# Kernel tuning notes

Measured on AMD Instinct MI355X. Metric: run time of the kernel, lower is better.

## Reference

```python
"""Hybrid bidirectional encoder trunk: DEPTH layers of parallel head groups.

Each layer: h = RMSNorm(x); one combined input projection h @ w_in is split into
three branches (bidirectional S5 state-space group, 2-D neighbourhood attention,
LongNet-style dilated sliding-window attention), each with its own SiLU gate path.
The gated branch outputs are concatenated over head groups and passed through a
single output projection, then added to the residual. A final RMSNorm follows.

Inputs:  x (BATCH, SEQ, D_MODEL) float32 plus per-layer parameters (leading DEPTH axis)
         and one T5 relative-position bias table shared by all layers.
Output:  (BATCH, SEQ, D_MODEL)
"""
import jax, jax.numpy as jnp
from jax import lax
import numpy as np

D_MODEL = 1024
BATCH = 4
SEQ = 4096
DEPTH = 2

HEAD_DIM = 64
W_SSM = 512
W_NA = 512
W_DIL = 512
MIX_WIDTH = W_SSM + W_NA + W_DIL
SSM_GROUP = 16
SSM_GROUPS = W_SSM // SSM_GROUP
SSM_STATE = 64
N_DIRS = 2
NA_HEADS = W_NA // HEAD_DIM
DIL_HEADS = W_DIL // HEAD_DIM
GRID_W = 64
NA_MAX_ROWS = 8
NA_COLS = 16
DIL_PATTERNS = ((128, 1), (512, 4), (2048, 16))
DIL_PAD = 1024
Q_BLOCK = 128
T5_BUCKETS = 32
T5_MAX_DIST = 1024
DT_MIN = 1e-3
DT_MAX = 1e-1
RMS_EPS = 1e-6
NEG_INF = -1e30
IN_COLS = 2 * W_SSM + 4 * W_NA + 4 * W_DIL
SPLIT_SIZES = (W_SSM, W_SSM, W_NA, W_NA, W_NA, W_NA, W_DIL, W_DIL, W_DIL, W_DIL)


def rmsnorm(x, g):
    xf = x.astype(jnp.float32)
    y = xf * lax.rsqrt(jnp.mean(xf * xf, axis=-1, keepdims=True) + RMS_EPS)
    return (y * g.astype(jnp.float32)).astype(x.dtype)


def _t5_bucket(rel):
    """T5 bidirectional relative-position bucket for static integer offsets (key - query)."""
    nb = T5_BUCKETS // 2
    max_exact = nb // 2
    n = np.abs(rel)
    large = max_exact + (np.log(np.maximum(n, 1) / max_exact) / np.log(T5_MAX_DIST / max_exact)
                         * (nb - max_exact)).astype(np.int32)
    large = np.minimum(large, nb - 1)
    return (np.where(rel > 0, nb, 0) + np.where(n < max_exact, n, large)).astype(np.int32)


def _ssm_combine(left, right):
    a_l, b_l = left
    a_r, b_r = right
    return a_r * a_l, a_r * b_l + b_r


def ssm_branch(xa, lam_re, lam_im, log_dt, b_re, b_im, c_re, c_im, d_skip, glu_w, glu_b):
    """Bidirectional S5: groups of 16 channels drive a 64-dim complex diagonal state (MIMO)."""
    f32 = jnp.float32
    bsz, s, _ = xa.shape
    u = xa.astype(f32).reshape(bsz, s, SSM_GROUPS, SSM_GROUP)
    y = d_skip.astype(f32).reshape(SSM_GROUPS, SSM_GROUP) * u
    for direction in range(N_DIRS):
        lam = lax.complex(lam_re[direction].astype(f32), lam_im[direction].astype(f32))
        dt = jnp.exp(log_dt[direction].astype(f32))[:, None]
        lam_bar = jnp.exp(lam * dt)
        b = lax.complex(b_re[direction].astype(f32), b_im[direction].astype(f32))
        b_bar = ((lam_bar - 1.0) / lam)[..., None] * b
        bu = jnp.einsum('gpc,bsgc->bsgp', b_bar, u)
        decay = jnp.broadcast_to(lam_bar, bu.shape)
        _, h = lax.associative_scan(_ssm_combine, (decay, bu), axis=1, reverse=(direction == 1))
        c = lax.complex(c_re[direction].astype(f32), c_im[direction].astype(f32))
        y = y + jnp.einsum('gcp,bsgp->bsgc', c, h).real
    y = y.reshape(bsz, s, W_SSM)
    g = jax.nn.gelu(y)
    out = g * jax.nn.sigmoid(g @ glu_w.astype(f32) + glu_b.astype(f32))
    return out.astype(xa.dtype)


def na_branch(q, k, v, rpb):
    """2-D neighbourhood attention over the (ROWS, GRID_W) token grid, window wr x NA_COLS."""
    bsz, s, _ = q.shape
    rows = s // GRID_W
    wr = min(NA_MAX_ROWS, rows)

    def heads(t):
        return t.reshape(bsz, rows, GRID_W, NA_HEADS, HEAD_DIM).transpose(0, 3, 1, 2, 4)

    q5 = heads(q) * (HEAD_DIM ** -0.5)
    k5 = heads(k)
    v5 = heads(v)
    j = np.arange(GRID_W)
    col_start = np.clip(j - NA_COLS // 2, 0, GRID_W - NA_COLS)
    col_idx = col_start[:, None] + np.arange(NA_COLS)[None, :]
    col_rel = col_idx - j[:, None] + (NA_COLS - 1)
    rpb_cols = rpb[:, :, col_rel]

    def row_fn(r):
        rs = jnp.clip(r - wr // 2, 0, rows - wr)
        qr = lax.dynamic_index_in_dim(q5, r, axis=2, keepdims=False)
        kr = lax.dynamic_slice_in_dim(k5, rs, wr, axis=2)[:, :, :, col_idx]
        vr = lax.dynamic_slice_in_dim(v5, rs, wr, axis=2)[:, :, :, col_idx]
        row_rel = rs + jnp.arange(wr) - r + (NA_MAX_ROWS - 1)
        bias = jnp.take(rpb_cols, row_rel, axis=1).transpose(0, 2, 1, 3)
        logits = jnp.einsum('bhjd,bhrjcd->bhjrc', qr, kr).astype(jnp.float32) + bias.astype(jnp.float32)
        p = jax.nn.softmax(logits.reshape(bsz, NA_HEADS, GRID_W, wr * NA_COLS), axis=-1)
        p = p.reshape(logits.shape).astype(v.dtype)
        return jnp.einsum('bhjrc,bhrjcd->bhjd', p, vr)

    out = lax.map(row_fn, jnp.arange(rows))
    return out.transpose(1, 0, 3, 2, 4).reshape(bsz, s, W_NA)


def dilated_branch(q, k, v, t5_bias):
    """Centred dilated sliding-window attention, patterns merged by softmax denominators."""
    bsz, s, _ = q.shape

    def heads(t):
        return t.reshape(bsz, s, DIL_HEADS, HEAD_DIM).transpose(0, 2, 1, 3)

    pad = ((0, 0), (0, 0), (DIL_PAD, DIL_PAD), (0, 0))
    qh = heads(q) * (HEAD_DIM ** -0.5)
    kp = jnp.pad(heads(k), pad)
    vp = jnp.pad(heads(v), pad)
    qi = np.arange(Q_BLOCK)
    patterns = []
    for w, d in DIL_PATTERNS:
        half = (w // 2) // d
        steps = np.arange(-half, half + 1)
        rel = d * steps
        bias = t5_bias[_t5_bucket(rel)].T
        idx = qi[:, None] + d * (steps + half)[None, :]
        patterns.append((d, half, rel, idx, bias))

    def block_fn(s0):
        qb = lax.dynamic_slice_in_dim(qh, s0, Q_BLOCK, axis=2)
        lses, outs = [], []
        for d, half, rel, idx, bias in patterns:
            seg_len = Q_BLOCK + 2 * half * d
            start = s0 + DIL_PAD - half * d
            kg = lax.dynamic_slice_in_dim(kp, start, seg_len, axis=2)[:, :, idx]
            vg = lax.dynamic_slice_in_dim(vp, start, seg_len, axis=2)[:, :, idx]
            logits = jnp.einsum('bhqd,bhqkd->bhqk', qb, kg).astype(jnp.float32) + bias[:, None, :].astype(jnp.float32)
            pos = s0 + qi[:, None] + rel[None, :]
            logits = jnp.where((pos >= 0) & (pos < s), logits, NEG_INF)
            m = jnp.max(logits, axis=-1, keepdims=True)
            p = jnp.exp(logits - m)
            den = jnp.sum(p, axis=-1, keepdims=True)
            outs.append(jnp.einsum('bhqk,bhqkd->bhqd', p, vg.astype(jnp.float32)) / den)
            lses.append(m + jnp.log(den))
        wts = jax.nn.softmax(jnp.stack(lses), axis=0)
        return jnp.sum(wts * jnp.stack(outs), axis=0).astype(q.dtype)

    out = lax.map(block_fn, jnp.arange(s // Q_BLOCK) * Q_BLOCK)
    return out.transpose(1, 0, 3, 2, 4).reshape(bsz, s, W_DIL)


def setup_inputs(seed: int = 0) -> dict:
    key = jax.random.key(seed)
    ks = jax.random.split(key, 20)
    f32 = jnp.float32
    G, P, C = SSM_GROUPS, SSM_STATE, SSM_GROUP
    nrm = lambda k, shape, sc: jax.random.normal(k, shape, f32) * sc
    lam_im_base = jnp.pi * jnp.arange(P, dtype=f32)
    return {
        "x": nrm(ks[0], (BATCH, SEQ, D_MODEL), 1.0),
        "norm_g": 1.0 + nrm(ks[1], (DEPTH, D_MODEL), 0.02),
        "w_in": nrm(ks[2], (DEPTH, D_MODEL, IN_COLS), D_MODEL ** -0.5),
        "w_out": nrm(ks[3], (DEPTH, MIX_WIDTH, D_MODEL), MIX_WIDTH ** -0.5),
        "ssm_lam_re": -0.5 + nrm(ks[4], (DEPTH, N_DIRS, G, P), 0.01),
        "ssm_lam_im": lam_im_base + nrm(ks[5], (DEPTH, N_DIRS, G, P), 0.01),
        "ssm_log_dt": jax.random.uniform(ks[6], (DEPTH, N_DIRS, G), f32, np.log(DT_MIN), np.log(DT_MAX)),
        "ssm_b_re": nrm(ks[7], (DEPTH, N_DIRS, G, P, C), (2 * C) ** -0.5),
        "ssm_b_im": nrm(ks[8], (DEPTH, N_DIRS, G, P, C), (2 * C) ** -0.5),
        "ssm_c_re": nrm(ks[9], (DEPTH, N_DIRS, G, C, P), P ** -0.5),
        "ssm_c_im": nrm(ks[10], (DEPTH, N_DIRS, G, C, P), P ** -0.5),
        "ssm_d": nrm(ks[11], (DEPTH, W_SSM), 1.0),
        "glu_w": nrm(ks[12], (DEPTH, W_SSM, W_SSM), W_SSM ** -0.5),
        "glu_b": nrm(ks[13], (DEPTH, W_SSM), 0.01),
        "na_rpb": nrm(ks[14], (DEPTH, NA_HEADS, 2 * NA_MAX_ROWS - 1, 2 * NA_COLS - 1), 0.1),
        "t5_bias": nrm(ks[15], (T5_BUCKETS, DIL_HEADS), 0.1),
        "final_g": 1.0 + nrm(ks[16], (D_MODEL,), 0.02),
    }


def reference(x, norm_g, w_in, w_out, ssm_lam_re, ssm_lam_im, ssm_log_dt, ssm_b_re, ssm_b_im,
              ssm_c_re, ssm_c_im, ssm_d, glu_w, glu_b, na_rpb, t5_bias, final_g):
    split_points = [int(v) for v in np.cumsum(SPLIT_SIZES)[:-1]]
    for l in range(DEPTH):
        h = rmsnorm(x, norm_g[l])
        proj = h @ w_in[l]
        xa, za, qb, kb, vb, zb, qc, kc, vc, zc = jnp.split(proj, split_points, axis=-1)
        ya = ssm_branch(xa, ssm_lam_re[l], ssm_lam_im[l], ssm_log_dt[l], ssm_b_re[l], ssm_b_im[l],
                        ssm_c_re[l], ssm_c_im[l], ssm_d[l], glu_w[l], glu_b[l]) * jax.nn.silu(za)
        yb = na_branch(qb, kb, vb, na_rpb[l]) * jax.nn.silu(zb)
        yc = dilated_branch(qc, kc, vc, t5_bias) * jax.nn.silu(zc)
        x = x + jnp.concatenate([ya, yb, yc], axis=-1) @ w_out[l]
    return rmsnorm(x, final_g)
```

## Files before the change

kernel.hip:

```cpp
#include <hip/hip_runtime.h>
#include <cstdio>
#include <cstdint>
#include <cmath>

typedef unsigned short bf16_t;

constexpr int NB = 4, SEQ = 4096, DM = 1024, NTOK = NB * SEQ, DEPTH = 2;
constexpr int IN_COLS = 5120, MIXW = 1536;
constexpr float RMS_EPS = 1e-6f;
constexpr int LCH = 16;
constexpr int NCHUNK = SEQ / LCH;
constexpr int NCHUNK_TOT = NB * NCHUNK;
constexpr int PLD = 4608;
constexpr int PC_ZA = 0, PC_QB = 512, PC_QC = 1024, PC_KB = 1536, PC_VB = 2048, PC_ZB = 2560, PC_KC = 3072, PC_VC = 3584, PC_ZC = 4096;
__host__ __device__ __forceinline__ int inproj_src_col(int n) {
    if (n < 512) return n;
    const int pc = n - 512, s = pc >> 9;
    const int seg = (s == 0) ? 1 : (s == 1) ? 2 : (s == 2) ? 6 : (s == 3) ? 3 : (s == 4) ? 4 : (s == 5) ? 5 : (s == 6) ? 7 : (s == 7) ? 8 : 9;
    return seg * 512 + (pc & 511);
}

constexpr size_t OFF_CTL = 0;
constexpr size_t OFF_SS = 1u << 20;
constexpr size_t OFF_PROJ = 2u << 20;
// ... 548 lines not shown
    const bf16x8 bq0 = *(const bf16x8*)qp, bq1 = *(const bf16x8*)(qp + 32);
    const int col = w0 - j + 32, c4 = col & 3;
    const float* tb = rpbs + (((size_t)c4 * 8 + h) * 15 + (rs - r + 7)) * 64 + (col - c4) + 4 * g;
    const int kc0 = w0 + 4 * g - cs;
    State st; st.m = MFLOOR; st.l = 0.f;
#pragma unroll
    for (int mt = 0; mt < 4; ++mt) st.acc[mt] = (f32x4){0.f, 0.f, 0.f, 0.f};
    Bias bs; bs.b0 = *(const f32x4*)tb; bs.b1 = *(const f32x4*)(tb + 16);
    __syncthreads();
    const int kbase = (rs - Rb) * 32;
    const LdsBases Bn = lds_bases(Kimg, Vimg, kbase + q, kbase + 4 * g + qq, lane);
    QF qf; qf.q0 = bq0; qf.q1 = bq1;
    auto mk = [=](f32x4& t0, f32x4& t1) {
#pragma unroll
        for (int x = 0; x < 4; ++x) { if ((unsigned)(kc0 + x) >= 16u) t0[x] = NEG; if ((unsigned)(kc0 + 16 + x) >= 16u) t1[x] = NEG; } };
#pragma unroll 2
    for (int ks = 0; ks < 8; ++ks) {
        Bias nb = bs; if (ks + 1 < 8) { const float* tp = tb + (ks + 1) * 64; nb.b0 = *(const f32x4*)tp; nb.b1 = *(const f32x4*)(tp + 16); }
        lds_step(st, qf, Bn, ks * 4096, bs, mk);
        bs = nb;
    }
    finish(st, dry ? dry + (((size_t)bt * 8 + wave) * 16 + q) * 64 : pb_ + tq * PLD + PC_QB + h * 64, pb_ + tq * PLD + PC_ZB + h * 64, lane);
    __syncthreads();
}

template <class PF>
__device__ __forceinline__ void stage_keys(bf16_t* pb_, int h, int kcol, int vcol, int nkeys, PF posfn, LAS char* Kimg, LAS char* Vimg, int lane, int wave) {
    const int kl = lane >> 3, c = lane & 7;
    for (int ii = wave; ii < nkeys / 8; ii += 8) {
        const int key = 8 * ii + kl; int pos = posfn(key); pos = pos < 0 ? 0 : (pos > SEQ - 1 ? SEQ - 1 : pos);
        const bf16_t* row = pb_ + (size_t)pos * PLD + h * 64;
        __builtin_amdgcn_global_load_lds((const unsigned*)(row + kcol + ((c ^ fK(key)) * 8)), (LAS unsigned*)(Kimg + ii * 1024), 16, 0, 0);
        __builtin_amdgcn_global_load_lds((const unsigned*)(row + vcol + ((c ^ fV(key)) * 8)), (LAS unsigned*)(Vimg + ii * 1024), 16, 0, 0);
    }
}
template <int VAR = 0>
__device__ __forceinline__ void dil_block_task(bf16_t* proj, const float* tbl, int bt, LAS char* lds, int wave, bf16_t* dry) {
    int lane = hw_lane();
    const int qb = bt & 15, h = (bt >> 4) & 7, b = bt >> 7;
    const int q = lane & 15, g = lane >> 4, qq = q >> 2;
    const int q0 = qb * 256;
    const int ra = 4 * (wave >> 1) + (wave & 1), rb = ra + 2;
    bf16_t* pb_ = proj + (size_t)b * SEQ * PLD;
    LAS char* Kimg = lds; LAS char* Vimg = lds + DIL_IMG;
    if (VAR != 4) stage_keys(pb_, h, PC_KC, PC_VC, 400, [&](int k) { return q0 - 64 + k; }, Kimg, Vimg, lane, wave);
    QF qa, qbf;
    { const bf16_t* qp = pb_ + (size_t)(q0 + ra + 16 * q) * PLD + PC_QC + h * 64 + g * 8; qa.q0 = *(const bf16x8*)qp; qa.q1 = *(const bf16x8*)(qp + 32);
      qp += 2 * PLD; qbf.q0 = *(const bf16x8*)qp; qbf.q1 = *(const bf16x8*)(qp + 32); }
    State sa, sb; sa.m = MFLOOR; sa.l = 0.f; sb.m = MFLOOR; sb.l = 0.f;
#pragma unroll
    for (int mt = 0; mt < 4; ++mt) { sa.acc[mt] = (f32x4){0.f, 0.f, 0.f, 0.f}; sb.acc[mt] = (f32x4){0.f, 0.f, 0.f, 0.f}; }
    const unsigned to2 = (unsigned)((h * 3 + 2) * TBW + TBOFF + 4 * g - 16 * q);
    __syncthreads();
    {
        const bool needm = (q0 - 64 < 0) || (q0 + 15 + 383 - 64 > SEQ - 1);
        const LdsBases Ba = lds_bases(Kimg, Vimg, ra + q, ra + 4 * g + qq, lane), Bb = lds_bases(Kimg, Vimg, rb + q, rb + 4 * g + qq, lane);
#pragma unroll 2
        for (int ks = 0; ks < (VAR == 3 ? 0 : 12); ++ks) {
            Bias bs; bs.b0 = *(const f32x4*)(tbl + (to2 + (unsigned)(ks * 32))); bs.b1 = *(const f32x4*)(tbl + (to2 + (unsigned)(ks * 32 + 16)));
            const int u0 = ks * 32;
            auto mk = [&](int pk) { return [=](f32x4& t0, f32x4& t1) { if (needm) {
#pragma unroll
                for (int x = 0; x < 4; ++x) { if ((unsigned)(pk + x) >= (unsigned)SEQ) t0[x] = NEG; if ((unsigned)(pk + 16 + x) >= (unsigned)SEQ) t1[x] = NEG; } } }; };
            lds_step(sa, qa, Ba, ks * 4096, bs, mk(q0 + ra + u0 - 64 + 4 * g));
            lds_step(sb, qbf, Bb, ks * 4096, bs, mk(q0 + rb + u0 - 64 + 4 * g));
        }
    }
    __syncthreads();
    asm volatile("" : "+v"(lane));
#pragma unroll 1
    for (int t = 0; t < (VAR == 2 ? 0 : 2); ++t) {
        const int q = lane & 15, g = lane >> 4, qq = q >> 2;
        const unsigned to1 = (unsigned)((h * 3 + 1) * TBW + TBOFF + 4 * g - 4 * q);
        const int c0 = 2 * t;
        if (VAR != 4) stage_keys(pb_, h, PC_KC, PC_VC, 392, [&](int k) { const int cl = k >= 196 ? 1 : 0; return q0 - 256 + c0 + cl + 4 * (k - 196 * cl); }, Kimg, Vimg, lane, wave);
        const int r = t == 0 ? ra : rb, cl = r & 1, kb = cl * 196 + (r >> 2);
        const bool needm = (q0 - 256 < 0) || (q0 + 15 + 4 * 127 > SEQ - 1);
        const LdsBases Bc = lds_bases(Kimg, Vimg, kb + q, kb + 4 * g + qq, lane);
        __syncthreads();
#pragma unroll 2
        for (int ks = 0; ks < 6; ++ks) {
            Bias bs; bs.b0 = *(const f32x4*)(tbl + (to1 + (unsigned)(ks * 32))); bs.b1 = *(const f32x4*)(tbl + (to1 + (unsigned)(ks * 32 + 16)));
            const int u0 = ks * 32;
            const int pk = q0 + r + 4 * (u0 - 64 + 4 * g);
            auto mk = [=](f32x4& t0, f32x4& t1) { if (needm) {
#pragma unroll
                for (int x = 0; x < 4; ++x) { if ((unsigned)(pk + 4 * x) >= (unsigned)SEQ) t0[x] = NEG; if ((unsigned)(pk + 4 * (16 + x)) >= (unsigned)SEQ) t1[x] = NEG; } } };
            if (t == 0) lds_step(sa, qa, Bc, ks * 4096, bs, mk);
            else        lds_step(sb, qbf, Bc, ks * 4096, bs, mk);
        }
        __syncthreads();
    }
    lane = hw_lane();
    {
    const int q = lane & 15, g = lane >> 4, qq = q >> 2;
    LAS char* wbuf = lds + wave * 16384;
    const char* kbase = (const char*)(pb_ + PC_KC + h * 64); const char* vbase = (const char*)(pb_ + PC_VC + h * 64);
    const int kl = lane >> 3, c = lane & 7;
    const unsigned to0 = (unsigned)(T5TB_F + (h * 4 + (q & 3)) * TBW + TBOFF + 4 * g - (q & ~3));
    struct RowStage { u32x4 k[4], v[4]; };
#pragma unroll 1
    for (int t = 0; t < (VAR == 1 ? 0 : 2); ++t) {
        const int qr = q0 + (t == 0 ? ra : rb);
        auto issue = [&](int ks, RowStage& s, Bias& bsn) {
            const int pbase = qr + 16 * (ks * 32 - 64);
#pragma unroll
            for (int i = 0; i < 4; ++i) { int pos = pbase + 16 * (8 * i + kl); pos = pos < 0 ? 0 : (pos > SEQ - 1 ? SEQ - 1 : pos);
                const unsigned off = (unsigned)pos * (unsigned)(PLD * 2) + (unsigned)c * 16u;
                s.k[i] = *(const u32x4*)(kbase + off); s.v[i] = *(const u32x4*)(vbase + off); }
            bsn.b0 = *(const f32x4*)(tbl + (to0 + (unsigned)(ks * 32))); bsn.b1 = *(const f32x4*)(tbl + (to0 + (unsigned)(ks * 32 + 16)));
        };
        auto compute = [&](int ks, const RowStage& s, const Bias& bsn, State& st, const QF& qf) {
            LAS char* Kw = wbuf + (ks & 1) * 8192; LAS char* Vw = Kw + 4096;
#pragma unroll
            for (int i = 0; i < 4; ++i) { const int key = 8 * i + kl;
                *(LAS u32x4*)(Kw + key * 128 + ((c ^ fK(key)) * 16)) = s.k[i]; *(LAS u32x4*)(Vw + key * 128 + ((c ^ fV(key)) * 16)) = s.v[i]; }
            const LdsBases Bw = lds_bases(Kw, Vw, q, 4 * g + qq, lane);
            const int pbase = qr + 16 * (ks * 32 - 64); const bool needm = pbase < 0 || pbase + 31 * 16 > SEQ - 1; const int pk = pbase + 64 * g;
            lds_step(st, qf, Bw, 0, bsn, [=](f32x4& t0, f32x4& t1) { if (needm) {
#pragma unroll
                for (int x = 0; x < 4; ++x) { if ((unsigned)(pk + 16 * x) >= (unsigned)SEQ) t0[x] = NEG; if ((unsigned)(pk + 16 * (16 + x)) >= (unsigned)SEQ) t1[x] = NEG; } } });
        };
        RowStage A, B; Bias X, Y;
        issue(0, A, X); issue(1, B, Y);
        compute(0, A, X, sa, qa); issue(2, A, X); compute(1, B, Y, sa, qa); issue(3, B, Y); compute(2, A, X, sa, qa); issue(4, A, X); compute(3, B, Y, sa, qa); compute(4, A, X, sa, qa);
        { const State ts = sa; sa = sb; sb = ts; const QF tq = qa; qa = qbf; qbf = tq; }
    }
    }
    asm volatile("" : "+v"(lane));
    { const int q = lane & 15;
    finish(sa, dry ? dry + (((size_t)bt * 16 + ra) * 16 + q) * 64 : pb_ + (size_t)(q0 + ra + 16 * q) * PLD + PC_QC + h * 64, pb_ + (size_t)(q0 + ra + 16 * q) * PLD + PC_ZC + h * 64, lane);
    finish(sb, dry ? dry + (((size_t)bt * 16 + rb) * 16 + q) * 64 : pb_ + (size_t)(q0 + rb + 16 * q) * PLD + PC_QC + h * 64, pb_ + (size_t)(q0 + rb + 16 * q) * PLD + PC_ZC + h * 64, lane); }
    __syncthreads();
}
#undef LAS
}
constexpr int NWAVES = 8;
#define GAS __attribute__((address_space(1)))
#define LAS __attribute__((address_space(3)))
typedef unsigned v4u __attribute__((ext_vector_type(4)));
typedef float f32x4 __attribute__((ext_vector_type(4)));
typedef GAS unsigned gu32;
#define RLX_AGENT __ATOMIC_RELAXED, __HIP_MEMORY_SCOPE_AGENT

constexpr size_t SZ_WINT = (size_t)IN_COLS * DM * 2, SZ_WOUTT = (size_t)DM * MIXW * 2, SZ_GLUT = 512 * 512 * 2, SZ_TM = (size_t)32 * 256 * 512 * 2, SZ_MS = (size_t)32 * 256 * 256 * 2;
constexpr size_t OFF_WOUTT0 = OFF_W, OFF_WOUTT1 = OFF_WOUTT0 + SZ_WOUTT, OFF_WINT1 = OFF_WOUTT1 + SZ_WOUTT, OFF_GLUT1 = OFF_WINT1 + SZ_WINT, OFF_TM1 = OFF_GLUT1 + SZ_GLUT, OFF_MS1 = OFF_TM1 + SZ_TM;
constexpr size_t WS_NEED = OFF_MS1 + SZ_MS;
constexpr size_t DO_WINT0 = 0, DO_GLUT0 = DO_WINT0 + SZ_WINT, DO_TM0 = DO_GLUT0 + SZ_GLUT, DO_MS0 = DO_TM0 + SZ_TM;
static_assert(DO_MS0 + SZ_MS <= (size_t)NTOK * DM * 4, "layer-0 tables fit in d_out");
static_assert(WS_NEED <= (size_t)256 * 1024 * 1024, "workspace map fits 256 MiB");
constexpr size_t CTL_ZERO_BYTES = 262144;
constexpr int CW_BAR = 1024;
constexpr int CW_WORK = 256;
constexpr size_t OFF_T5TB = 524288;
constexpr size_t OFF_RPBS = OFF_T5TB + (size_t)(att::T5TB_F + att::T5S_F) * 4;
static_assert(OFF_RPBS + (size_t)att::RPBS_F * 4 <= OFF_SS, "small tables fit in the control MiB");

constexpr int RING_BYTES = 131072;
constexpr int MISC_OFF = RING_BYTES;
constexpr int LDS_BYTES = 147456;
static_assert(NWAVES * att::WAVE_LDS <= RING_BYTES && 2 * att::NA_IMG <= RING_BYTES && 2 * att::DIL_IMG <= RING_BYTES, "attention LDS");

#define XB_TMO      128
#define XB_XCNT(j)  (256  + 64 * (j))
#define XB_XSUB(j)  (1280 + 64 * (j))
#define XB_XGEN(j)  (2304 + 64 * (j))
#define XB_TOP      3328
#define XB_TOPGEN   3392
#define XCD_BAR_WORDS 3456
#define XB_SPIN_CAP (1u << 18)
__device__ __forceinline__ unsigned xb_ld(unsigned* p)              { return __hip_atomic_load(p, __ATOMIC_RELAXED, __HIP_MEMORY_SCOPE_AGENT); }
__device__ __forceinline__ unsigned xb_add(unsigned* p, unsigned v) { return __hip_atomic_fetch_add(p, v, __ATOMIC_RELAXED, __HIP_MEMORY_SCOPE_AGENT); }
__device__ __forceinline__ unsigned xb_xcc_id() { return (unsigned)__builtin_amdgcn_s_getreg((3 << 11) | 20) & 0xFu; }
#define XB_SPIN(cond, bar) do { unsigned _sp = 0; while (cond) { __builtin_amdgcn_s_sleep(1); \
    if ((++_sp & 255u) == 0u) { if (xb_ld(&(bar)[XB_TMO])) break; if (_sp > XB_SPIN_CAP) { atomicAdd(&(bar)[XB_TMO], 1u); break; } } } } while (0)
struct XcdBarrier { unsigned* bar; unsigned x; volatile LAS unsigned* st; };
__device__ __forceinline__ XcdBarrier xcd_barrier_post(unsigned* bar, volatile LAS unsigned* st, int wave_s) {
    XcdBarrier b; b.bar = bar; b.x = xb_xcc_id(); b.st = st;
    if (wave_s == 0 && hw_lane() == 0) (void)xb_add(&bar[XB_XCNT(b.x)], 1u);
    return b;
}
__device__ __forceinline__ void xcd_barrier_complete(unsigned* bar, unsigned x, unsigned& nloc, unsigned& nx) {
    const unsigned G = gridDim.x * gridDim.y * gridDim.z;
    unsigned sum, cnt, mine, sp = 0u;
    for (;;) {
        sum = 0u; cnt = 0u; mine = 0u;
#pragma unroll
        for (unsigned j = 0; j < 16; ++j) { const unsigned c = xb_ld(&bar[XB_XCNT(j)]); sum += c; cnt += (c > 0u) ? 1u : 0u; mine = (j == x) ? c : mine; }
        if (sum == G) break;
        __builtin_amdgcn_s_sleep(1);
        if ((++sp & 255u) == 0u) { if (xb_ld(&bar[XB_TMO])) break; if (sp > XB_SPIN_CAP) { atomicAdd(&bar[XB_TMO], 1u); break; } }
    }
    nloc = mine > 0u ? mine : 1u; nx = cnt > 0u ? cnt : 1u;
}
__device__ __forceinline__ void xcd_barrier(const XcdBarrier& b, int wave_s) {
    asm volatile("s_waitcnt vmcnt(0)" ::: "memory");
    __syncthreads();
    if (wave_s == 0 && hw_lane() == 0) {
        unsigned* bar = b.bar;
        __builtin_amdgcn_s_waitcnt(0);
        unsigned nloc = b.st[0], nx = b.st[1];
        if (nloc == 0u) { xcd_barrier_complete(bar, b.x, nloc, nx); b.st[0] = nloc; b.st[1] = nx; }
        const unsigned old = xb_add(&bar[XB_XSUB(b.x)], 1u);
        const unsigned gen = old / nloc;
        if (old + 1u == (gen + 1u) * nloc) {
            __builtin_amdgcn_fence(__ATOMIC_RELEASE, "agent");
            asm volatile("s_waitcnt vmcnt(0)" ::: "memory");
            const unsigned og = xb_add(&bar[XB_TOP], 1u);
            const unsigned tg = og / nx;
            if (og + 1u == (tg + 1u) * nx) xb_add(&bar[XB_TOPGEN], 1u);
            else XB_SPIN(xb_ld(&bar[XB_TOPGEN]) == tg, bar);
            __builtin_amdgcn_fence(__ATOMIC_ACQUIRE, "agent");
            xb_add(&bar[XB_XGEN(b.x)], 1u);
            asm volatile("s_waitcnt vmcnt(0)" ::: "memory");
        } else {
            XB_SPIN(xb_ld(&bar[XB_XGEN(b.x)]) == gen, bar);
            __builtin_amdgcn_fence(__ATOMIC_ACQUIRE, "agent");
            asm volatile("s_waitcnt vmcnt(0)" ::: "memory");
        }
    }
    __syncthreads();
}

struct Args { const float* in[17]; float* out; unsigned char* ws; int ph_lo, ph_hi; int li, skip; };

__device__ __forceinline__ float wave_sum(float v) {
#pragma unroll
    for (int o = 1; o < 64; o <<= 1) v += __shfl_xor(v, o);
    return v;
}
__device__ __forceinline__ unsigned pk2(float lo, float hi) { return f2bf(lo) | (f2bf(hi) << 16); }

__device__ __forceinline__ void p0_transpose_item(const float* W, int K, int Nsrc, bf16_t* WT, int k0, int n0s, int n0d, const float* kscale, LAS float* scr, int lane) {
    float tv[32];
#pragma unroll
    for (int i = 0; i < 32; ++i) { const int kk = 2 * i + (lane >> 5); tv[i] = W[(size_t)(k0 + kk) * Nsrc + n0s + (lane & 31)]; }
    const float ksc = kscale ? kscale[k0 + lane] : 1.f;
#pragma unroll
    for (int i = 0; i < 32; ++i) { const int kk = 2 * i + (lane >> 5); scr[kk * 33 + (lane & 31)] = tv[i] * __shfl(ksc, kk); }
    asm volatile("s_waitcnt lgkmcnt(0)" ::: "memory");
    const int c = lane & 7;
#pragma unroll
    for (int j = 0; j < 4; ++j) { const int n = (lane >> 3) + 8 * j; const LAS float* s = scr + (8 * c) * 33 + n;
        v4u o; o.x = pk2(s[0 * 33], s[1 * 33]); o.y = pk2(s[2 * 33], s[3 * 33]); o.z = pk2(s[4 * 33], s[5 * 33]); o.w = pk2(s[6 * 33], s[7 * 33]);
        *(v4u*)(WT + (size_t)(n0d + n) * K + k0 + 8 * c) = o; }
    asm volatile("s_waitcnt lgkmcnt(0)" ::: "memory");
}
__device__ __forceinline__ void p0_xrow(const float* xrow, bf16_t* orow, float* ssrow, int lane) {
    const f32x4* xr = (const f32x4*)xrow + lane;
    f32x4 v[4]; float s = 0.f;
#pragma unroll
    for (int j = 0; j < 4; ++j) { v[j] = xr[64 * j]; s += (v[j].x * v[j].x + v[j].y * v[j].y) + (v[j].z * v[j].z + v[j].w * v[j].w); }
    s = wave_sum(s);
    unsigned long long* o8 = (unsigned long long*)orow + lane;
#pragma unroll
    for (int j = 0; j < 4; ++j) o8[64 * j] = (unsigned long long)pk2(v[j].x, v[j].y) | ((unsigned long long)pk2(v[j].z, v[j].w) << 32);
    if (lane < 16) ssrow[lane] = lane == 0 ? s : 0.f;
}
__device__ __forceinline__ int t5_bucket_dev(int rel) {
    const int n = rel < 0 ? -rel : rel;
    const int large = 8 + (n >= 15) + (n >= 27) + (n >= 50) + (n >= 91) + (n >= 166) + (n >= 305) + (n >= 559);
    return (rel > 0 ? 16 : 0) + (n < 8 ? n : large);
}
__device__ __forceinline__ void p0_ssm_tables(const Args& a, int l, int g, int d, bf16_t* TM, bf16_t* Ms, LAS float* scr, int wave_s) {
    int tid = wave_s * 64 + hw_lane(); asm volatile("" : "+v"(tid));
    LAS float* pw = scr;
    LAS float* fc = pw + 64 * 17 * 2;
    LAS float* Cc = fc + 2 * 64 * 2;
    LAS float* Bb = Cc + 2048;
    LAS float* C2 = Bb + 2048;
    LAS float* B2 = C2 + 2048;
    LAS float* Kt = B2 + 2048;
    const float* lam_re = a.in[4]; const float* lam_im = a.in[5]; const float* log_dt = a.in[6];
    const float* b_re = a.in[7]; const float* b_im = a.in[8]; const float* c_re = a.in[9]; const float* c_im = a.in[10]; const float* dskip = a.in[11];
    const int pg = (l * 2 + d) * 32 + g, pg2 = (l * 2 + (1 - d)) * 32 + g;
    if (tid < 128) {
        const int o = tid >> 6, p = tid & 63, pgx = o == 0 ? pg : pg2;
        const float lre = lam_re[pgx * 64 + p], lim = lam_im[pgx * 64 + p], dt = expf(log_dt[pgx]);
        const float er = expf(lre * dt), lbr = er * cosf(lim * dt), lbi = er * sinf(lim * dt);
        const float nr = lbr - 1.f, ni = lbi, den = lre * lre + lim * lim;
        fc[(o * 64 + p) * 2] = (nr * lre + ni * lim) / den; fc[(o * 64 + p) * 2 + 1] = (ni * lre - nr * lim) / den;
        if (o == 0) { float wr = 1.f, wi = 0.f;
            for (int k = 0; k <= 16; ++k) { pw[(p * 17 + k) * 2] = wr; pw[(p * 17 + k) * 2 + 1] = wi; const float t = wr * lbr - wi * lbi; wi = wr * lbi + wi * lbr; wr = t; } }
    }
    __syncthreads();
    for (int i = tid; i < 1024; i += NWAVES * 64) {
        Cc[i * 2] = c_re[(size_t)pg * 1024 + i]; Cc[i * 2 + 1] = c_im[(size_t)pg * 1024 + i];
        { const int p = i >> 4; const float br = b_re[(size_t)pg * 1024 + i], bi = b_im[(size_t)pg * 1024 + i], fr = fc[p * 2], fi = fc[p * 2 + 1];
          Bb[i * 2] = fr * br - fi * bi; Bb[i * 2 + 1] = fr * bi + fi * br; }
        if (d == 0) {
            C2[i * 2] = c_re[(size_t)pg2 * 1024 + i]; C2[i * 2 + 1] = c_im[(size_t)pg2 * 1024 + i];
            const int p = i >> 4; const float br = b_re[(size_t)pg2 * 1024 + i], bi = b_im[(size_t)pg2 * 1024 + i], fr = fc[(64 + p) * 2], fi = fc[(64 + p) * 2 + 1];
            B2[i * 2] = fr * br - fi * bi; B2[i * 2 + 1] = fr * bi + fi * br; }
    }
    __syncthreads();
    {
        const int kh = tid >> 8, c = (tid >> 4) & 15, cp = tid & 15;
        float Kk[8];
#pragma unroll
        for (int k = 0; k < 8; ++k) Kk[k] = 0.f;
        float k0o = 0.f;
#pragma unroll 2
        for (int p = 0; p < 64; ++p) {
            const float Cr = Cc[(c * 64 + p) * 2], Ci = Cc[(c * 64 + p) * 2 + 1], br = Bb[(p * 16 + cp) * 2], bi = Bb[(p * 16 + cp) * 2 + 1];
            const LAS float* pwp = pw + (p * 17 + kh * 8) * 2;
#pragma unroll
            for (int k = 0; k < 8; ++k) { const float pr = pwp[2 * k], pi = pwp[2 * k + 1]; const float wr = Cr * pr - Ci * pi, wi = Cr * pi + Ci * pr; Kk[k] += wr * br - wi * bi; }
            if (d == 0 && kh == 0) k0o += C2[(c * 64 + p) * 2] * B2[(p * 16 + cp) * 2] - C2[(c * 64 + p) * 2 + 1] * B2[(p * 16 + cp) * 2 + 1];
        }
#pragma unroll
        for (int k = 0; k < 8; ++k) Kt[(kh * 8 + k) * 256 + c * 16 + cp] = Kk[k];
        if (d == 0 && kh == 0) Kt[16 * 256 + c * 16 + cp] = k0o;
    }
    __syncthreads();
    for (int idx = tid; idx < 256 * 128; idx += NWAVES * 64) {
        const int row = idx >> 7, col = (idx & 127) * 2, t = row >> 4, cc = row & 15, s_ = col >> 4, c2 = col & 15;
        const int k = d == 0 ? t - s_ : s_ - t;
        if (k < 0 || (d == 1 && k == 0)) continue;
        float v0 = Kt[k * 256 + cc * 16 + c2], v1 = Kt[k * 256 + cc * 16 + c2 + 1];
        if (k == 0) { v0 += Kt[16 * 256 + cc * 16 + c2]; v1 += Kt[16 * 256 + cc * 16 + c2 + 1];
            const float dd = dskip[l * 512 + g * 16 + cc]; if (c2 == cc) v0 += dd; if (c2 + 1 == cc) v1 += dd; }
        *(unsigned*)(TM + (size_t)row * 512 + col) = pk2(v0, v1);
    }
    {
        const int p = tid & 63, cq = tid >> 6;
#pragma unroll
        for (int h2 = 0; h2 < 2; ++h2) { const int c = cq + 8 * h2; const float Cr = Cc[(c * 64 + p) * 2], Ci = Cc[(c * 64 + p) * 2 + 1];
#pragma unroll 4
            for (int e = 1; e <= 16; ++e) { const float pr = pw[(p * 17 + e) * 2], pi = pw[(p * 17 + e) * 2 + 1]; const float wr = Cr * pr - Ci * pi, wi = Cr * pi + Ci * pr;
                const int t = d == 0 ? e - 1 : 16 - e; bf16_t* rowp = TM + (size_t)(t * 16 + c) * 512 + 256 + d * 128 + p;
                rowp[0] = (bf16_t)f2bf(wr); rowp[64] = (bf16_t)f2bf(-wi); } }
    }
    {
        const int sc = tid & 255, e = sc >> 4, cp = sc & 15, ph = tid >> 8, s_ = d == 0 ? 15 - e : e;
#pragma unroll 4
        for (int it = 0; it < 32; ++it) { const int p = ph + 2 * it; const float pr = pw[(p * 17 + e) * 2], pi = pw[(p * 17 + e) * 2 + 1], br = Bb[(p * 16 + cp) * 2], bi = Bb[(p * 16 + cp) * 2 + 1];
            Ms[(size_t)(d * 128 + p) * 256 + s_ * 16 + cp] = (bf16_t)f2bf(pr * br - pi * bi); Ms[(size_t)(d * 128 + 64 + p) * 256 + s_ * 16 + cp] = (bf16_t)f2bf(pr * bi + pi * br); }
    }
    __syncthreads();
}

constexpr int N_PHASES = 10;
__global__ void __launch_bounds__(NWAVES * 64, 2) mega_fwd(Args args) {
    extern __shared__ __attribute__((aligned(16))) unsigned char lds_raw[];
    LAS unsigned char* lds = (LAS unsigned char*)lds_raw;
    volatile LAS unsigned* MISC = (volatile LAS unsigned*)(lds + MISC_OFF);
    const int wave_s = __builtin_amdgcn_readfirstlane((int)threadIdx.x >> 6);
#define PHASE_LANES int lane = hw_lane(); asm volatile("" : "+v"(lane)); const int wave = wave_s; const int ptid = wave * 64 + lane; (void)ptid;
    const int G = gridDim.x; int vcu; { const int bx = blockIdx.x; vcu = (G % 8 == 0) ? (bx % 8) * (G / 8) + bx / 8 : bx; }
    unsigned char* ws = args.ws; unsigned char* dout = (unsigned char*)args.out;
    unsigned* ctl = (unsigned*)(ws + OFF_CTL);
    if (wave_s == 0) { const int l0 = hw_lane(); if (l0 < 32) MISC[l0] = 0u; }
    __syncthreads();
    XcdBarrier bar = xcd_barrier_post(ctl + CW_BAR + args.li * XCD_BAR_WORDS, MISC + 8, wave_s);
    const int lo = args.ph_lo, hi = args.ph_hi;
#ifndef REP_P0
#define REP_P0 1
#endif
#ifndef REP_INPROJ
#define REP_INPROJ 1
#endif
#ifndef REP_EG
#define REP_EG 1
#endif
#ifndef DRY_NA
#define DRY_NA 0
#endif
#ifndef DRY_DIL
#define DRY_DIL 0
#endif
#ifndef REP_SCAN
#define REP_SCAN 1
#endif
#ifndef REP_Y
#define REP_Y 1
#endif
#ifndef DRYVAR
#define DRYVAR 0
#endif
#ifndef CT_SKIP
#define CT_SKIP 0
#endif
#ifndef PHASE_MASK
#define PHASE_MASK 0x3ff
#endif
#define INR(k) (lo <= (k) && (k) < hi)
#define IN(k) (((PHASE_MASK >> ((k) == 9 ? 5 : (k))) & 1) && INR(k))
#define INL(j) (((PHASE_MASK >> ((j) + 1)) & 1) && INR(pb + (j)))
#define SEAM(k) do { if (INR(k) && INR((k) + 1)) xcd_barrier(bar, wave_s); } while (0)

    bf16_t* proj = (bf16_t*)(ws + OFF_PROJ); bf16_t* xag = (bf16_t*)(ws + OFF_XAG); bf16_t* xb = (bf16_t*)(ws + OFF_XB); float* Ebuf = (float*)(ws + OFF_XB);
    bf16_t* Gb = (bf16_t*)(ws + OFF_G); float* sspart = (float*)(ws + OFF_SS);
    float* rpbs = (float*)(ws + OFF_RPBS); float* t5tb = (float*)(ws + OFF_T5TB);
    const int dry = (args.skip >> 8) & 1; bf16_t* dryp = dry ? Gb : nullptr;

    if (IN(0)) for (int rep_ = 0; rep_ < REP_P0; ++rep_) {
        PHASE_LANES
        const int NTB = 128;
        for (int ti = vcu; ti < NTB; ti += G) {
            const int l = ti >> 6, g = (ti >> 1) & 31, d = ti & 1;
            bf16_t* TM = (bf16_t*)(l == 0 ? dout + DO_TM0 : ws + OFF_TM1) + (size_t)g * 256 * 512;
            bf16_t* Ms = (bf16_t*)(l == 0 ? dout + DO_MS0 : ws + OFF_MS1) + (size_t)g * 256 * 256;
            p0_ssm_tables(args, l, g, d, TM, Ms, (LAS float*)lds, wave_s);
        }
        {
            const float* rpb = args.in[14]; const float* t5 = args.in[15];
            for (int i = vcu * NWAVES * 64 + ptid; i < att::RPBS_F; i += G * NWAVES * 64) {
                const int ii = i & 63, rr = (i >> 6) % 15, h = (i / (64 * 15)) & 7, c = (i / (64 * 15 * 8)) & 3, l = i / (64 * 15 * 8 * 4); const int cr = ii + c - 17;
                rpbs[i] = (ii + c < 64 && cr >= 0 && cr <= 30) ? rpb[(((size_t)l * 8 + h) * 15 + rr) * 31 + cr] * 1.4426950408889634f : 0.f; }
            for (int i = vcu * NWAVES * 64 + ptid; i < att::T5TB_F + att::T5S_F; i += G * NWAVES * 64) {
                int h, pat, idx;
                if (i < att::T5TB_F) { idx = i % att::TBW; pat = (i / att::TBW) % 3; h = i / (3 * att::TBW); }
                else { const int i2 = i - att::T5TB_F; const int c = (i2 / att::TBW) & 3; h = i2 / (4 * att::TBW); pat = 0; idx = i2 % att::TBW - c; }
                const int w = idx - att::TBOFF; const int d = pat == 0 ? 16 : (pat == 1 ? 4 : 1);
                t5tb[i] = (idx >= 0 && w >= 0 && w <= 128) ? t5[t5_bucket_dev(d * (w - 64)) * 8 + h] * 1.4426950408889634f : att::NEG; }
        }
        {
            LAS float* scr = (LAS float*)(lds + wave * 16384);
            constexpr int I_IN = (DM / 64) * (IN_COLS / 32), I_OUT = (MIXW / 64) * (DM / 32), I_GLU = (512 / 64) * (512 / 32), I_L = I_IN + I_OUT + I_GLU, I_TOT = 2 * I_L + NTOK;
            const int NW_ALL = G * NWAVES, gw = vcu * NWAVES + wave; const bool tblk = vcu < NTB && G > NTB;
            const int NW2 = tblk ? 0 : (G - NTB) * NWAVES, gw2 = (vcu - NTB) * NWAVES + wave;
            const int P1N = G > NTB ? 9 : (I_TOT + NW_ALL - 1) / NW_ALL, I_P1 = P1N * NW_ALL < I_TOT ? P1N * NW_ALL : I_TOT;
            for (int pass = 0; pass < 2; ++pass) {
                const int i0 = pass == 0 ? gw : I_P1 + gw2, i1 = pass == 0 ? I_P1 : I_TOT, st = pass == 0 ? NW_ALL : NW2;
                if (pass == 1 && NW2 == 0) break;
                for (int it = i0; it < i1; it += st) {
                    if (it >= 2 * I_L) { const int mrow = it - 2 * I_L; p0_xrow(args.in[0] + (size_t)mrow * DM, xb + (size_t)mrow * DM, sspart + (size_t)mrow * 16, lane); continue; }
                    const int l = it / I_L; int r = it % I_L;
                    if (r < I_IN) { const int nblk = IN_COLS / 32, kb = r / nblk, nb = r % nblk;
                        p0_transpose_item(args.in[2] + (size_t)l * DM * IN_COLS, DM, IN_COLS, (bf16_t*)(l == 0 ? dout + DO_WINT0 : ws + OFF_WINT1), 64 * kb, inproj_src_col(32 * nb), 32 * nb, args.in[1] + l * DM, scr, lane); continue; }
                    r -= I_IN;
                    if (r < I_OUT) { const int nblk = DM / 32, kb = r / nblk, nb = r % nblk;
                        p0_transpose_item(args.in[3] + (size_t)l * MIXW * DM, MIXW, DM, (bf16_t*)(ws + (l == 0 ? OFF_WOUTT0 : OFF_WOUTT1)), 64 * kb, 32 * nb, 32 * nb, nullptr, scr, lane); continue; }
                    r -= I_OUT;
                    { const int nblk = 512 / 32, kb = r / nblk, nb = r % nblk;
                        p0_transpose_item(args.in[12] + (size_t)l * 512 * 512, 512, 512, (bf16_t*)(l == 0 ? dout + DO_GLUT0 : ws + OFF_GLUT1), 64 * kb, 32 * nb, 32 * nb, nullptr, scr, lane); }
                }
            }
        }
    }
    SEAM(0);

    for (int l = 0; l < DEPTH; ++l) {
        const int pb = 1 + 4 * l;
        const bf16_t* WinT = (const bf16_t*)(l == 0 ? dout + DO_WINT0 : ws + OFF_WINT1);
        const bf16_t* WoutT = (const bf16_t*)(ws + (l == 0 ? OFF_WOUTT0 : OFF_WOUTT1));
        const bf16_t* GluT = (const bf16_t*)(l == 0 ? dout + DO_GLUT0 : ws + OFF_GLUT1);
        const bf16_t* TM = (const bf16_t*)(l == 0 ? dout + DO_TM0 : ws + OFF_TM1);
        const bf16_t* Ms = (const bf16_t*)(l == 0 ? dout + DO_MS0 : ws + OFF_MS1);
        if (INL(0)) for (int rep_ = 0; rep_ < REP_INPROJ; ++rep_) {
            pg8::Gemm gm{xb, WinT, DM, DM, DM, 0, 0}; pg8::StaticOrder S; S.init(NTOK, IN_COLS, G, (int)blockIdx.x);
            pg8::EpiInProj E{sspart, proj, xag};
            pg8::gemm_phase<pg8::EpiInProj, pg8::StaticOrder>(lds, gm, S, E, wave_s);
        }
        SEAM(pb + 0);
        if (INL(1)) {
            constexpr int NCHAIN = 128;
            if (!(args.skip & 1)) for (int cid = vcu; cid < NCHAIN; cid += G) {
                const int g = cid >> 2, b = cid & 3;
                { pg8::Gemm gm{xag, Ms, 512, 256, 256, (size_t)NCHUNK_TOT * 512, (size_t)256 * 256}; pg8::OneUnit S; S.u = pg8::Unit{b, 0, g};
                  pg8::EpiE E{Ebuf};
                  pg8::gemm_phase<pg8::EpiE, pg8::OneUnit>(lds, gm, S, E, wave_s); }
                asm volatile("s_waitcnt vmcnt(0)" ::: "memory"); __syncthreads();
                {
                    PHASE_LANES
                    const float* lam_re = args.in[4]; const float* lam_im = args.in[5]; const float* log_dt = args.in[6];
                    LAS float* sx = (LAS float*)lds;
#pragma unroll 1
                    for (int d = 0; d < 2; ++d) {
                        const int p = lane, pg = (l * 2 + d) * 32 + g;
                        const float lre = lam_re[pg * 64 + p], lim = lam_im[pg * 64 + p], dt = expf(log_dt[pg]);
                        const float er = expf(lre * dt); float ar = er * cosf(lim * dt), ai = er * sinf(lim * dt);
#pragma unroll
                        for (int i = 0; i < 4; ++i) { const float t = ar * ar - ai * ai; ai = 2.f * ar * ai; ar = t; }
                        const float* Ep = Ebuf + ((size_t)g * NCHUNK_TOT + b * NCHUNK) * 256 + d * 128 + p;
                        bf16_t* Cp = xag + ((size_t)g * NCHUNK_TOT + b * NCHUNK) * 512 + 256 + d * 128 + p;
                        float er_[32], ei_[32];
#pragma unroll
                        for (int i = 0; i < 32; ++i) { const int s = wave * 32 + i, k = d == 0 ? s : NCHUNK - 1 - s; er_[i] = Ep[(size_t)k * 256]; ei_[i] = Ep[(size_t)k * 256 + 64]; }
                        float cr = 0.f, ci = 0.f;
#pragma unroll
                        for (int i = 0; i < 32; ++i) { const float xr = er_[i], xi = ei_[i]; er_[i] = cr; ei_[i] = ci; const float t = ar * cr - ai * ci + xr; ci = ar * ci + ai * cr + xi; cr = t; }
                        sx[(wave * 64 + lane) * 2] = cr; sx[(wave * 64 + lane) * 2 + 1] = ci;
                        float a32r = ar, a32i = ai;
#pragma unroll
                        for (int i = 0; i < 5; ++i) { const float t = a32r * a32r - a32i * a32i; a32i = 2.f * a32r * a32i; a32r = t; }
                        __syncthreads();
                        float inr = 0.f, ini = 0.f;
                        for (int j = 0; j < wave; ++j) { const float tr = sx[(j * 64 + lane) * 2], ti = sx[(j * 64 + lane) * 2 + 1]; const float t = a32r * inr - a32i * ini + tr; ini = a32r * ini + a32i * inr + ti; inr = t; }
                        float pr = inr, pi = ini;
#pragma unroll
                        for (int i = 0; i < 32; ++i) { const int s = wave * 32 + i, k = d == 0 ? s : NCHUNK - 1 - s;
                            Cp[(size_t)k * 512] = (bf16_t)f2bf(er_[i] + pr); Cp[(size_t)k * 512 + 64] = (bf16_t)f2bf(ei_[i] + pi);
                            const float t = ar * pr - ai * pi; pi = ar * pi + ai * pr; pr = t; }
                        __syncthreads();
                    }
                }
                asm volatile("s_waitcnt vmcnt(0)" ::: "memory"); __syncthreads();
                { pg8::Gemm gm{xag, TM, 512, 512, 512, (size_t)NCHUNK_TOT * 512, (size_t)256 * 512}; pg8::OneUnit S; S.u = pg8::Unit{b, 0, g};
                  pg8::EpiY E{Gb};
                  pg8::gemm_phase<pg8::EpiY, pg8::OneUnit>(lds, gm, S, E, wave_s); }
                __syncthreads();
            }
            {
                const float* rp = rpbs + (size_t)l * 4 * 8 * 15 * 64;
                int nNA, naB, naS, nDI, diB, diS;
                if (G == 2 * NCHAIN) {
                    if (vcu < NCHAIN) { nNA = 6; naB = vcu * 6; naS = 1; nDI = 1; diB = vcu; diS = 1; }
                    else { nNA = 2; naB = NCHAIN * 6 + (vcu - NCHAIN) * 2; naS = 1; nDI = 3; diB = NCHAIN + (vcu - NCHAIN) * 3; diS = 1; }
                } else { nNA = (1024 - vcu + G - 1) / G; naB = vcu; naS = G; nDI = (512 - vcu + G - 1) / G; diB = vcu; diS = G; }
#pragma unroll 1
                for (int i = 0; i < ((args.skip & 2) ? 0 : nNA); ++i) att::na_block_task(proj, rp, naB + i * naS, (LAS char*)lds, wave_s, dryp);
#ifdef DILVAR
                if (dry) { for (int i = 0; i < ((args.skip & 4) ? 0 : nDI); ++i) att::dil_block_task<DILVAR>(proj, t5tb, diB + i * diS, (LAS char*)lds, wave_s, dryp); } else
#endif
#pragma unroll 1
                for (int i = 0; i < ((args.skip & 4) ? 0 : nDI); ++i) att::dil_block_task(proj, t5tb, diB + i * diS, (LAS char*)lds, wave_s, dryp);
            }
        }
        SEAM(pb + 1);
        if (INL(2)) {
            pg8::Gemm gm{Gb, GluT, 512, 512, 512, 0, 0}; pg8::StaticOrder S; S.init(NTOK, 512, G, (int)blockIdx.x);
            pg8::EpiGlu E{Gb, args.in[13] + l * 512, proj, dry};
            pg8::gemm_phase<pg8::EpiGlu, pg8::StaticOrder>(lds, gm, S, E, wave_s);
        }
        SEAM(pb + 2);
        if (INL(3)) {
            pg8::Gemm gm{proj, WoutT, PLD, MIXW, MIXW, 0, 0}; pg8::StaticOrder S; S.init(NTOK, DM, G, (int)blockIdx.x);
            pg8::EpiOutProj E{l == 0 ? args.in[0] : args.out, args.out, xb, sspart, l == 0 ? 1 : 0, dry};
            pg8::gemm_phase<pg8::EpiOutProj, pg8::StaticOrder>(lds, gm, S, E, wave_s);
        }
        SEAM(pb + 3);
    }
    if (IN(9)) {
        PHASE_LANES
        const float* fg = args.in[16];
        const int gw = vcu * NWAVES + wave, NGW = G * NWAVES;
        for (int m = gw; m < NTOK; m += NGW) {
            const f32x4* sp = (const f32x4*)(sspart + (size_t)m * 16);
            const f32x4 s0 = sp[0], s1 = sp[1], s2 = sp[2], s3 = sp[3];
            const float ss = (((s0[0] + s0[1]) + (s0[2] + s0[3])) + ((s1[0] + s1[1]) + (s1[2] + s1[3]))) + (((s2[0] + s2[1]) + (s2[2] + s2[3])) + ((s3[0] + s3[1]) + (s3[2] + s3[3])));
            const float rinv = rsqrtf(ss * (1.0f / DM) + RMS_EPS);
            f32x4* xr = (f32x4*)(args.out + (size_t)m * DM) + lane;
#pragma unroll
            for (int j = 0; j < 4; ++j) { const f32x4 gv = *((const f32x4*)fg + lane + 64 * j); const f32x4 ov = xr[64 * j] * rinv * gv; if (!dry) xr[64 * j] = ov; else asm volatile("" :: "v"(ov)); }
        }
    }
#undef IN
#undef INL
#undef INR
#undef SEAM
}
#ifndef EXTRA_PLAN
#define EXTRA_PLAN
#endif
#define HOST_PLAN launch_mega(d_in, d_out, d_ws, stream, 0, N_PHASES, 0, 0); EXTRA_PLAN
static int g_grid = 0;
static void launch_mega(void* const* d_in, void* d_out, void* d_ws, hipStream_t stream, int lo, int hi, int li, int skip) {
    Args a{};
    for (int i = 0; i < 17; ++i) a.in[i] = (const float*)d_in[i];
    a.out = (float*)d_out; a.ws = (unsigned char*)d_ws; a.ph_lo = lo; a.ph_hi = hi; a.li = li; a.skip = skip;
    hipLaunchKernelGGL(mega_fwd, dim3(g_grid), dim3(NWAVES * 64), LDS_BYTES, stream, a);
    const hipError_t le = hipPeekAtLastError();
    if (le != hipSuccess) fprintf(stderr, "kernel_launch: launch failed: %s (grid %d)\n", hipGetErrorName(le), g_grid);
}
extern "C" void kernel_launch(void* const* d_in, const int* in_sizes, int n_in, void* d_out, int out_size, void* d_ws, size_t ws_size, hipStream_t stream) {
    if (g_grid == 0) {
        if (n_in != 17 || in_sizes[0] != NTOK * DM || out_size != NTOK * DM || ws_size < WS_NEED) { fprintf(stderr, "kernel_launch: unexpected shapes (n_in %d in0 %d out %d ws %zu need %zu)\n", n_in, n_in > 0 ? in_sizes[0] : -1, out_size, ws_size, (size_t)WS_NEED); g_grid = -1; return; }
        int dev = 0, cus = 0, per_cu = 0;
        if (hipGetDevice(&dev) != hipSuccess || hipDeviceGetAttribute(&cus, hipDeviceAttributeMultiprocessorCount, dev) != hipSuccess) { g_grid = -1; return; }
        if (hipFuncSetAttribute((const void*)mega_fwd, hipFuncAttributeMaxDynamicSharedMemorySize, LDS_BYTES) != hipSuccess) { fprintf(stderr, "kernel_launch: hipFuncSetAttribute failed\n"); g_grid = -1; return; }
        if (hipOccupancyMaxActiveBlocksPerMultiprocessor(&per_cu, (const void*)mega_fwd, NWAVES * 64, LDS_BYTES) != hipSuccess || per_cu < 1) { fprintf(stderr, "kernel_launch: occupancy query says %d\n", per_cu); per_cu = 1; }
        (void)hipGetLastError();
        g_grid = cus * 1;
    }
    if (g_grid < 0) return;
    (void)hipMemsetAsync((char*)d_ws + OFF_CTL, 0, CTL_ZERO_BYTES, stream);
    HOST_PLAN
}
```

Before: 958.4 us.

## Fuse GLU GEMM into scan/attention phase with per-batch completion counters

Removes the separate GLU GEMM phase and its grid-wide barrier. The GLU GEMM tiles are now run inside the attention phase by the second half of the blocks, each waiting on a per-(layer, batch) atomic counter that the SSM scan blocks bump once their Y output is written. Attention block assignment is also reshuffled so the GLU-running blocks get less NA work. This adds spin-waits and release/acquire fences, and it assumes the counter region is zeroed and that the per-batch target count of 32 is correct.

```diff
diff --git a/kernel.hip b/kernel.hip
--- a/kernel.hip
+++ b/kernel.hip
@@ -724,6 +724,7 @@
 constexpr size_t CTL_ZERO_BYTES = 262144;
 constexpr int CW_BAR = 1024;
 constexpr int CW_WORK = 256;
+constexpr int CW_YDONE = 512;
 constexpr size_t OFF_T5TB = 524288;
 constexpr size_t OFF_RPBS = OFF_T5TB + (size_t)(att::T5TB_F + att::T5S_F) * 4;
 static_assert(OFF_RPBS + (size_t)att::RPBS_F * 4 <= OFF_SS, "small tables fit in the control MiB");
@@ -912,7 +913,7 @@
     __syncthreads();
 }
 
-constexpr int N_PHASES = 10;
+constexpr int N_PHASES = 8;
 __global__ void __launch_bounds__(NWAVES * 64, 2) mega_fwd(Args args) {
     extern __shared__ __attribute__((aligned(16))) unsigned char lds_raw[];
     LAS unsigned char* lds = (LAS unsigned char*)lds_raw;
@@ -954,10 +955,10 @@
 #define CT_SKIP 0
 #endif
 #ifndef PHASE_MASK
-#define PHASE_MASK 0x3ff
+#define PHASE_MASK 0xff
 #endif
 #define INR(k) (lo <= (k) && (k) < hi)
-#define IN(k) (((PHASE_MASK >> ((k) == 9 ? 5 : (k))) & 1) && INR(k))
+#define IN(k) (((PHASE_MASK >> ((k) == 7 ? 4 : (k))) & 1) && INR(k))
 #define INL(j) (((PHASE_MASK >> ((j) + 1)) & 1) && INR(pb + (j)))
 #define SEAM(k) do { if (INR(k) && INR((k) + 1)) xcd_barrier(bar, wave_s); } while (0)
 
@@ -1014,7 +1015,7 @@
     SEAM(0);
 
     for (int l = 0; l < DEPTH; ++l) {
-        const int pb = 1 + 4 * l;
+        const int pb = 1 + 3 * l;
         const bf16_t* WinT = (const bf16_t*)(l == 0 ? dout + DO_WINT0 : ws + OFF_WINT1);
         const bf16_t* WoutT = (const bf16_t*)(ws + (l == 0 ? OFF_WOUTT0 : OFF_WOUTT1));
         const bf16_t* GluT = (const bf16_t*)(l == 0 ? dout + DO_GLUT0 : ws + OFF_GLUT1);
@@ -1072,15 +1073,20 @@
                 { pg8::Gemm gm{xag, TM, 512, 512, 512, (size_t)NCHUNK_TOT * 512, (size_t)256 * 512}; pg8::OneUnit S; S.u = pg8::Unit{b, 0, g};
                   pg8::EpiY E{Gb};
                   pg8::gemm_phase<pg8::EpiY, pg8::OneUnit>(lds, gm, S, E, wave_s); }
-                __syncthreads();
+                asm volatile("s_waitcnt vmcnt(0)" ::: "memory"); __syncthreads();
+                if (wave_s == 0 && hw_lane() == 0) {
+                    __builtin_amdgcn_fence(__ATOMIC_RELEASE, "agent"); asm volatile("s_waitcnt vmcnt(0)" ::: "memory");
+                    __hip_atomic_fetch_add(ctl + CW_YDONE + (l * 4 + b) * 64, 1u, __ATOMIC_RELAXED, __HIP_MEMORY_SCOPE_AGENT);
+                }
             }
             {
                 const float* rp = rpbs + (size_t)l * 4 * 8 * 15 * 64;
-                int nNA, naB, naS, nDI, diB, diS;
+                int nNA, naB, naS, nDI, diB, diS, nGL, glB, glS;
                 if (G == 2 * NCHAIN) {
-                    if (vcu < NCHAIN) { nNA = 6; naB = vcu * 6; naS = 1; nDI = 1; diB = vcu; diS = 1; }
-                    else { nNA = 2; naB = NCHAIN * 6 + (vcu - NCHAIN) * 2; naS = 1; nDI = 3; diB = NCHAIN + (vcu - NCHAIN) * 3; diS = 1; }
-                } else { nNA = (1024 - vcu + G - 1) / G; naB = vcu; naS = G; nDI = (512 - vcu + G - 1) / G; diB = vcu; diS = G; }
+                    const int x = (vcu & (NCHAIN - 1)) >> 5, j = vcu & 31;
+                    if (vcu < NCHAIN) { nNA = 7; naB = x * 224 + j; naS = 32; nDI = 1; diB = x * 32 + j; diS = 32; nGL = 0; glB = 0; glS = 1; }
+                    else { nNA = 1; naB = 896 + x * 32 + j; naS = 32; nDI = 3; diB = NCHAIN + x * 96 + j; diS = 32; nGL = 1; glB = vcu - NCHAIN; glS = 1; }
+                } else { nNA = (1024 - vcu + G - 1) / G; naB = vcu; naS = G; nDI = (512 - vcu + G - 1) / G; diB = vcu; diS = G; nGL = (128 - vcu + G - 1) / G; glB = vcu; glS = G; }
 #pragma unroll 1
                 for (int i = 0; i < ((args.skip & 2) ? 0 : nNA); ++i) att::na_block_task(proj, rp, naB + i * naS, (LAS char*)lds, wave_s, dryp);
 #ifdef DILVAR
@@ -1088,23 +1094,31 @@
 #endif
 #pragma unroll 1
                 for (int i = 0; i < ((args.skip & 4) ? 0 : nDI); ++i) att::dil_block_task(proj, t5tb, diB + i * diS, (LAS char*)lds, wave_s, dryp);
+#pragma unroll 1
+                for (int i = 0; i < ((args.skip & 8) ? 0 : nGL); ++i) {
+                    const int u = glB + i * glS, bq = u >> 5;
+                    if (wave_s == 0) {
+                        unsigned* cw = ctl + CW_YDONE + (l * 4 + bq) * 64; unsigned sp = 0;
+                        while (__builtin_amdgcn_readfirstlane(__hip_atomic_load(cw, __ATOMIC_RELAXED, __HIP_MEMORY_SCOPE_AGENT)) < 32u) { __builtin_amdgcn_s_sleep(2); if (++sp > (1u << 22)) break; }
+                        __builtin_amdgcn_fence(__ATOMIC_ACQUIRE, "agent"); asm volatile("s_waitcnt vmcnt(0)" ::: "memory");
+                    }
+                    __syncthreads();
+                    pg8::Gemm gm{Gb, GluT, 512, 512, 512, 0, 0}; pg8::OneUnit S; S.u = pg8::Unit{u >> 1, u & 1, 0};
+                    pg8::EpiGlu E{Gb, args.in[13] + l * 512, proj, dry};
+                    pg8::gemm_phase<pg8::EpiGlu, pg8::OneUnit>(lds, gm, S, E, wave_s);
+                    __syncthreads();
+                }
             }
         }
         SEAM(pb + 1);
         if (INL(2)) {
-            pg8::Gemm gm{Gb, GluT, 512, 512, 512, 0, 0}; pg8::StaticOrder S; S.init(NTOK, 512, G, (int)blockIdx.x);
-            pg8::EpiGlu E{Gb, args.in[13] + l * 512, proj, dry};
-            pg8::gemm_phase<pg8::EpiGlu, pg8::StaticOrder>(lds, gm, S, E, wave_s);
-        }
-        SEAM(pb + 2);
-        if (INL(3)) {
             pg8::Gemm gm{proj, WoutT, PLD, MIXW, MIXW, 0, 0}; pg8::StaticOrder S; S.init(NTOK, DM, G, (int)blockIdx.x);
             pg8::EpiOutProj E{l == 0 ? args.in[0] : args.out, args.out, xb, sspart, l == 0 ? 1 : 0, dry};
             pg8::gemm_phase<pg8::EpiOutProj, pg8::StaticOrder>(lds, gm, S, E, wave_s);
         }
-        SEAM(pb + 3);
-    }
-    if (IN(9)) {
+        SEAM(pb + 2);
+    }
+    if (IN(7)) {
         PHASE_LANES
         const float* fg = args.in[16];
         const int gw = vcu * NWAVES + wave, NGW = G * NWAVES;
```

Result: faster. 918.6 us (-4.2%).
